# Optimization experiments

Measured on AMD Instinct MI355X. Metric: run time of the kernel, lower is better.

The kernel has to match this reference:

```python
import jax, jax.numpy as jnp
from jax import lax
import numpy as np

D_MODEL = 1024
BATCH = 8
SEQ = 2048
DEPTH = 1
DEC_BATCH = 128
DEC_SEQ = 1

D_MIX = D_MODEL
D_S5 = D_MIX // 2
S5_GROUP = 16
S5_N_GROUPS = D_S5 // S5_GROUP
S5_STATE = 64
D_GDN = D_MIX - D_S5
GDN_HEAD_DIM = 128
GDN_HEADS = D_GDN // GDN_HEAD_DIM
GDN_CONV = 4
GDN_CHUNK = 64
D_FF = 2816
FFN_CONV = 3
NORM_EPS = 1e-6
D_IN = D_S5 + 4 * D_GDN + 2 * GDN_HEADS


def rmsnorm(x, g):
    xf = x.astype(jnp.float32)
    xf = xf * lax.rsqrt(jnp.mean(xf * xf, axis=-1, keepdims=True) + NORM_EPS)
    return (xf * g.astype(jnp.float32)).astype(x.dtype)


def l2norm(x):
    xf = x.astype(jnp.float32)
    return xf * lax.rsqrt(jnp.sum(xf * xf, axis=-1, keepdims=True) + NORM_EPS)


def causal_depthwise_conv(x, buf, w):
    width = w.shape[0]
    seq = x.shape[1]
    xp = jnp.concatenate([buf.astype(x.dtype), x], axis=1)
    y = xp[:, 0:seq] * w[0]
    for j in range(1, width):
        y = y + xp[:, j:j + seq] * w[j]
    return y, xp[:, seq:]


def s5_mixer(u, h0_re, h0_im, a_re, a_im, log_dt, b_re, b_im, c_re, c_im, d, w_glu):
    bsz, seq, _ = u.shape
    uf = u.astype(jnp.float32)
    ug = uf.reshape(bsz, seq, S5_N_GROUPS, S5_GROUP)
    ar = a_re.astype(jnp.float32)
    ai = a_im.astype(jnp.float32)
    dt = jnp.exp(log_dt.astype(jnp.float32))[:, None]
    mag = jnp.exp(ar * dt)
    ab_re = mag * jnp.cos(ai * dt)
    ab_im = mag * jnp.sin(ai * dt)
    den = ar * ar + ai * ai
    p = ab_re - 1.0
    f_re = (p * ar + ab_im * ai) / den
    f_im = (ab_im * ar - p * ai) / den
    bu_re = jnp.einsum('bsgc,gnc->bsgn', ug, b_re.astype(jnp.float32))
    bu_im = jnp.einsum('bsgc,gnc->bsgn', ug, b_im.astype(jnp.float32))
    x_re = f_re * bu_re - f_im * bu_im
    x_im = f_re * bu_im + f_im * bu_re
    h0r = h0_re.astype(jnp.float32)
    h0i = h0_im.astype(jnp.float32)
    x_re = x_re.at[:, 0].add(ab_re * h0r - ab_im * h0i)
    x_im = x_im.at[:, 0].add(ab_re * h0i + ab_im * h0r)
    a_full_re = jnp.broadcast_to(ab_re, x_re.shape)
    a_full_im = jnp.broadcast_to(ab_im, x_im.shape)

    def combine(e1, e2):
        a1r, a1i, b1r, b1i = e1
        a2r, a2i, b2r, b2i = e2
        return (a2r * a1r - a2i * a1i, a2r * a1i + a2i * a1r,
                a2r * b1r - a2i * b1i + b2r, a2r * b1i + a2i * b1r + b2i)

    _, _, h_re, h_im = lax.associative_scan(combine, (a_full_re, a_full_im, x_re, x_im), axis=1)
    y = (jnp.einsum('bsgn,gcn->bsgc', h_re, c_re.astype(jnp.float32))
         - jnp.einsum('bsgn,gcn->bsgc', h_im, c_im.astype(jnp.float32)))
    y = y.reshape(bsz, seq, D_S5) + d.astype(jnp.float32) * uf
    y = jax.nn.gelu(y)
    gl = y @ w_glu.astype(jnp.float32)
    out = gl[..., :D_S5] * jax.nn.sigmoid(gl[..., D_S5:])
    return out.astype(u.dtype), h_re[:, -1], h_im[:, -1]


def gdn_chunked(q, k, v, g, beta, s0):
    bsz, seq = q.shape[0], q.shape[1]
    nc = -(-seq // GDN_CHUNK)
    pad = nc * GDN_CHUNK - seq

    def prep(t):
        t = jnp.pad(t.astype(jnp.float32), [(0, 0), (0, pad)] + [(0, 0)] * (t.ndim - 2))
        t = t.reshape((bsz, nc, GDN_CHUNK) + t.shape[2:])
        return jnp.moveaxis(t, 3, 1)

    q, k, v, g, beta = prep(q), prep(k), prep(v), prep(g), prep(beta)
    dv = v.shape[-1]
    gc = jnp.cumsum(g, axis=-1)
    idx = jnp.arange(GDN_CHUNK)
    causal = idx[:, None] >= idx[None, :]
    strict = idx[:, None] > idx[None, :]
    decay = jnp.exp(jnp.where(causal, gc[..., :, None] - gc[..., None, :], -jnp.inf))
    kb = k * beta[..., None]
    vb = v * beta[..., None]
    lmat = jnp.where(strict, jnp.einsum('bhnid,bhnjd->bhnij', kb, k) * decay, 0.0)
    eye = jnp.eye(GDN_CHUNK, dtype=jnp.float32)
    rhs = jnp.concatenate([vb, kb * jnp.exp(gc)[..., None]], axis=-1)
    sol = lax.linalg.triangular_solve(eye + lmat, rhs, left_side=True, lower=True)
    u_c, w_c = sol[..., :dv], sol[..., dv:]
    attn = jnp.einsum('bhnid,bhnjd->bhnij', q, k) * decay
    qg = q * jnp.exp(gc)[..., None]
    kg = k * jnp.exp(gc[..., -1:] - gc)[..., None]
    glast = jnp.exp(gc[..., -1])
    xs = tuple(jnp.moveaxis(t, 2, 0) for t in (u_c, w_c, attn, qg, kg, glast))

    def step(s, inp):
        uu, ww, aa, qq, kk, gl = inp
        v_new = uu - jnp.einsum('bhcd,bhde->bhce', ww, s)
        o = jnp.einsum('bhcd,bhde->bhce', qq, s) + jnp.einsum('bhij,bhje->bhie', aa, v_new)
        s = s * gl[..., None, None] + jnp.einsum('bhcd,bhce->bhde', kk, v_new)
        return s, o

    s_fin, o = lax.scan(step, s0.astype(jnp.float32), xs)
    o = o.transpose(1, 0, 3, 2, 4).reshape(bsz, nc * GDN_CHUNK, GDN_HEADS, dv)[:, :seq]
    return o, s_fin


def gdn_mixer(qkv, z, beta_raw, a_raw, s0, conv_buf, conv_w, a_log, dt_bias, onorm_g):
    bsz, seq, _ = qkv.shape
    qkv_c, new_buf = causal_depthwise_conv(qkv, conv_buf, conv_w)
    qkv_c = jax.nn.silu(qkv_c)
    q = qkv_c[..., :D_GDN].reshape(bsz, seq, GDN_HEADS, GDN_HEAD_DIM)
    k = qkv_c[..., D_GDN:2 * D_GDN].reshape(bsz, seq, GDN_HEADS, GDN_HEAD_DIM)
    v = qkv_c[..., 2 * D_GDN:].reshape(bsz, seq, GDN_HEADS, GDN_HEAD_DIM)
    q = l2norm(q) * (GDN_HEAD_DIM ** -0.5)
    k = l2norm(k)
    beta = jax.nn.sigmoid(beta_raw.astype(jnp.float32))
    g = -jnp.exp(a_log.astype(jnp.float32)) * jax.nn.softplus(a_raw.astype(jnp.float32) + dt_bias.astype(jnp.float32))
    o, s_fin = gdn_chunked(q, k, v, g, beta, s0)
    zf = z.reshape(bsz, seq, GDN_HEADS, GDN_HEAD_DIM).astype(jnp.float32)
    o = rmsnorm(o, onorm_g) * jax.nn.silu(zf)
    return o.reshape(bsz, seq, D_GDN).astype(qkv.dtype), s_fin, new_buf


def conv_ffn(x, buf, w_up, conv_w, w_down):
    h = x @ w_up
    h, new_buf = causal_depthwise_conv(h, buf, conv_w)
    gate, up = h[..., :D_FF], h[..., D_FF:]
    return (jax.nn.silu(gate) * up) @ w_down, new_buf


def layer(x, s5_re, s5_im, gdn_s, gdn_buf, ffn_buf, norm1_g, w_in, s5_a_re, s5_a_im, s5_log_dt,
          s5_b_re, s5_b_im, s5_c_re, s5_c_im, s5_d, s5_w_glu, gdn_conv_w, gdn_a_log, gdn_dt_bias,
          gdn_onorm_g, w_out, norm2_g, ffn_w_up, ffn_conv_w, ffn_w_down):
    n = rmsnorm(x, norm1_g)
    proj = n @ w_in
    o0 = D_S5
    u_s5 = proj[..., :o0]
    qkv = proj[..., o0:o0 + 3 * D_GDN]
    z = proj[..., o0 + 3 * D_GDN:o0 + 4 * D_GDN]
    beta_raw = proj[..., o0 + 4 * D_GDN:o0 + 4 * D_GDN + GDN_HEADS]
    a_raw = proj[..., o0 + 4 * D_GDN + GDN_HEADS:]
    y_s5, s5_re, s5_im = s5_mixer(u_s5, s5_re, s5_im, s5_a_re, s5_a_im, s5_log_dt,
                                  s5_b_re, s5_b_im, s5_c_re, s5_c_im, s5_d, s5_w_glu)
    y_gdn, gdn_s, gdn_buf = gdn_mixer(qkv, z, beta_raw, a_raw, gdn_s, gdn_buf, gdn_conv_w,
                                      gdn_a_log, gdn_dt_bias, gdn_onorm_g)
    x = x + jnp.concatenate([y_s5, y_gdn], axis=-1) @ w_out
    y_ffn, ffn_buf = conv_ffn(rmsnorm(x, norm2_g), ffn_buf, ffn_w_up, ffn_conv_w, ffn_w_down)
    x = x + y_ffn
    return x, s5_re, s5_im, gdn_s, gdn_buf, ffn_buf


def setup_inputs(seed: int = 0) -> dict:
    key = jax.random.key(seed)
    ks = jax.random.split(key, 32)
    f32 = jnp.float32
    nrm = lambda k, shape, s: jax.random.normal(k, shape, f32) * s
    G, N = S5_N_GROUPS, S5_STATE
    a_im_base = jnp.pi * jnp.arange(N, dtype=f32)
    dt_g = jnp.exp(jax.random.uniform(ks[20], (DEPTH, GDN_HEADS), f32, np.log(1e-3), np.log(1e-1)))
    return {
        'x_prompt': nrm(ks[0], (BATCH, SEQ, D_MODEL), 1.0),
        'x_sample': nrm(ks[1], (DEC_BATCH, DEC_SEQ, D_MODEL), 1.0),
        'state_s5_re': nrm(ks[2], (DEPTH, DEC_BATCH, G, N), 0.5),
        'state_s5_im': nrm(ks[3], (DEPTH, DEC_BATCH, G, N), 0.5),
        'state_gdn': nrm(ks[4], (DEPTH, DEC_BATCH, GDN_HEADS, GDN_HEAD_DIM, GDN_HEAD_DIM), 0.3),
        'state_gdn_conv': nrm(ks[5], (DEPTH, DEC_BATCH, GDN_CONV - 1, 3 * D_GDN), 1.0),
        'state_ffn_conv': nrm(ks[6], (DEPTH, DEC_BATCH, FFN_CONV - 1, 2 * D_FF), 1.0),
        'norm1_g': 1.0 + nrm(ks[7], (DEPTH, D_MODEL), 0.02),
        'w_in': nrm(ks[8], (DEPTH, D_MODEL, D_IN), D_MODEL ** -0.5),
        's5_a_re': -0.5 + nrm(ks[9], (DEPTH, G, N), 0.01),
        's5_a_im': a_im_base + nrm(ks[10], (DEPTH, G, N), 0.01),
        's5_log_dt': jax.random.uniform(ks[11], (DEPTH, G), f32, np.log(1e-3), np.log(1e-1)),
        's5_b_re': nrm(ks[12], (DEPTH, G, N, S5_GROUP), (2 * S5_GROUP) ** -0.5),
        's5_b_im': nrm(ks[13], (DEPTH, G, N, S5_GROUP), (2 * S5_GROUP) ** -0.5),
        's5_c_re': nrm(ks[14], (DEPTH, G, S5_GROUP, N), N ** -0.5),
        's5_c_im': nrm(ks[15], (DEPTH, G, S5_GROUP, N), N ** -0.5),
        's5_d': nrm(ks[16], (DEPTH, D_S5), 0.5),
        's5_w_glu': nrm(ks[17], (DEPTH, D_S5, 2 * D_S5), D_S5 ** -0.5),
        'gdn_conv_w': nrm(ks[18], (DEPTH, GDN_CONV, 3 * D_GDN), GDN_CONV ** -0.5),
        'gdn_a_log': jnp.log(jax.random.uniform(ks[19], (DEPTH, GDN_HEADS), f32, 1.0, 16.0)),
        'gdn_dt_bias': dt_g + jnp.log(-jnp.expm1(-dt_g)),
        'gdn_onorm_g': 1.0 + nrm(ks[21], (DEPTH, GDN_HEAD_DIM), 0.02),
        'w_out': nrm(ks[22], (DEPTH, D_MIX, D_MODEL), D_MIX ** -0.5),
        'norm2_g': 1.0 + nrm(ks[23], (DEPTH, D_MODEL), 0.02),
        'ffn_w_up': nrm(ks[24], (DEPTH, D_MODEL, 2 * D_FF), D_MODEL ** -0.5),
        'ffn_conv_w': nrm(ks[25], (DEPTH, FFN_CONV, 2 * D_FF), FFN_CONV ** -0.5),
        'ffn_w_down': nrm(ks[26], (DEPTH, D_FF, D_MODEL), D_FF ** -0.5),
        'normf_g': 1.0 + nrm(ks[27], (D_MODEL,), 0.02),
    }


def reference(x_prompt, x_sample, state_s5_re, state_s5_im, state_gdn, state_gdn_conv, state_ffn_conv,
              norm1_g, w_in, s5_a_re, s5_a_im, s5_log_dt, s5_b_re, s5_b_im, s5_c_re, s5_c_im, s5_d,
              s5_w_glu, gdn_conv_w, gdn_a_log, gdn_dt_bias, gdn_onorm_g, w_out, norm2_g, ffn_w_up,
              ffn_conv_w, ffn_w_down, normf_g):
    f32 = jnp.float32
    xp, xs = x_prompt, x_sample
    p_new = ([], [], [], [], [])
    s_new = ([], [], [], [], [])
    for l in range(DEPTH):
        lw = (norm1_g[l], w_in[l], s5_a_re[l], s5_a_im[l], s5_log_dt[l], s5_b_re[l], s5_b_im[l],
              s5_c_re[l], s5_c_im[l], s5_d[l], s5_w_glu[l], gdn_conv_w[l], gdn_a_log[l], gdn_dt_bias[l],
# ... rest of the reference not shown
```

## Files before the change

kernel.hip:

```cpp
#include <hip/hip_runtime.h>
#include <hip/hip_cooperative_groups.h>
#include <cstdio>
namespace cg = cooperative_groups;

#ifndef MK_MULTI
#define MK_MULTI 0
#endif

typedef unsigned short bf16_t;
using bf16x8 = __attribute__((ext_vector_type(8))) short;
using f32x4 = __attribute__((ext_vector_type(4))) float;
using u32x4 = __attribute__((ext_vector_type(4))) unsigned;

#define DI __device__ __forceinline__

typedef __bf16 bf16x2_t __attribute__((ext_vector_type(2)));
typedef float f32x2_t __attribute__((ext_vector_type(2)));
DI bf16_t f2bf(float x) { __bf16 h = (__bf16)x; return __builtin_bit_cast(bf16_t, h); }
DI float bf2f(bf16_t b) { return __uint_as_float(((unsigned)b) << 16); }
DI unsigned pack2(float a, float b) { f32x2_t v = {a, b}; bf16x2_t r = __builtin_convertvector(v, bf16x2_t); return __builtin_bit_cast(unsigned, r); }
DI float bflo(unsigned u) { return __uint_as_float(u << 16); }
DI float bfhi(unsigned u) { return __uint_as_float(u & 0xffff0000u); }
DI float sigmoidf_(float x) { return 1.f / (1.f + __expf(-x)); }
DI float siluf_(float x) { return x / (1.f + __expf(-x)); }
DI float geluf_(float x) { float u = 0.7978845608028654f * (x + 0.044715f * x * x * x); float th = 1.f - 2.f / (1.f + __expf(2.f * u)); return 0.5f * x * (1.f + th); }
DI float wave_sum(float v) { for (int o = 32; o > 0; o >>= 1) v += __shfl_xor(v, o); return v; }
DI f32x4 mfma16(bf16x8 a, bf16x8 b, f32x4 c) { return __builtin_amdgcn_mfma_f32_16x16x32_bf16(a, b, c, 0, 0, 0); }

constexpr int NTOK = 16384;
constexpr int MROWS = 16512;
constexpr int NPROJ = 2560;
constexpr int SMEM_BYTES = 57344;

struct Params {
  const float *x_prompt, *x_sample, *st_s5_re, *st_s5_im, *st_gdn, *st_gdn_conv, *st_ffn_conv;
  const float *norm1_g, *w_in, *a_re, *a_im, *log_dt, *b_re, *b_im, *c_re, *c_im, *s5_d, *w_glu;
  const float *gdn_conv_w, *a_log, *dt_bias, *onorm_g, *w_out, *norm2_g, *w_up, *ffn_conv_w, *w_down, *normf_g;
  float *out;
  float *p_s5_re, *p_s5_im, *p_gdn, *p_gdn_conv, *p_ffn_conv, *s_s5_re, *s_s5_im, *s_gdn, *s_gdn_conv, *s_ffn_conv;
  float *ogdn;
  bf16_t *ys5;
  int *ctr; unsigned *bar; float *ba; float *glast; float *sproj;
  bf16_t *WinT, *WgluT, *WoutT, *WupT, *WdnT, *XN, *PROJ, *GDNI, *ACT;
};

DI const float* xin_row(const Params& p, int row) {
  return row < NTOK ? p.x_prompt + (size_t)row * 1024 : p.x_sample + (size_t)(row - NTOK) * 1024;
}

__shared__ int s_item;
DI int fetch_item(int* ctr) {
  __syncthreads();
  if (threadIdx.x == 0) s_item = atomicAdd(ctr, 1);
  __syncthreads();
  return s_item;
}

DI void lds_barrier() { asm volatile("s_waitcnt lgkmcnt(0)\n\ts_barrier" ::: "memory"); }

DI float block_sum(float v, float* red) {
  v = wave_sum(v);
  __syncthreads();
  if ((threadIdx.x & 63) == 0) red[threadIdx.x >> 6] = v;
  __syncthreads();
  return red[0] + red[1] + red[2] + red[3];
}

DI void transpose_item(const float* src, int ldsrc, int srccol0, int k0, bf16_t* dst, int lddst, int r0, float* tl) {
  const int t = threadIdx.x;
  float v[4][8];
  { const int jj = t & 31, kk = t >> 5;
#pragma unroll
    for (int kb = 0; kb < 4; ++kb)
#pragma unroll
      for (int i = 0; i < 8; ++i) v[kb][i] = src[(size_t)(k0 + kb * 64 + kk + 8 * i) * ldsrc + srccol0 + jj]; }
#pragma unroll
  for (int kb = 0; kb < 4; ++kb) {
    { const int jj = t & 31, kk = t >> 5;
#pragma unroll
      for (int i = 0; i < 8; ++i) tl[(kk + 8 * i) * 33 + jj] = v[kb][i]; }
    __syncthreads();
    { const int kk = t & 63, jj = t >> 6;
#pragma unroll
      for (int i = 0; i < 8; ++i) dst[(size_t)(r0 + jj + 4 * i) * lddst + k0 + kb * 64 + kk] = f2bf(tl[kk * 33 + jj + 4 * i]); }
    __syncthreads();
  }
}

DI int perm_col(int r0, int halfoff) {
  const int tt = r0 >> 7, rr = r0 & 127, wn = rr >> 6, half = (rr >> 5) & 1;
  return half * halfoff + tt * 64 + wn * 32;
}

__device__ void phase0(const Params& p, char* smem) {
  float* wt = (float*)smem;
  float* tl = (float*)(smem + 32768);
  for (int i = threadIdx.x; i < 8192; i += 256) { const int k = i >> 3, j = i & 7; wt[j * 1024 + k] = p.w_in[(size_t)k * 2568 + 2560 + j]; }
  __syncthreads();
  for (int i = blockIdx.x * 256 + threadIdx.x; i < 128 * NPROJ / 4; i += gridDim.x * 256) *(float4*)(p.sproj + (size_t)i * 4) = make_float4(0.f, 0.f, 0.f, 0.f);
  constexpr int NT_IN = 320, NT_GLU = 64, NT_OUT = 128, NT_UP = 704, NT_DN = 352;
  constexpr int nT = NT_IN + NT_GLU + NT_OUT + NT_UP + NT_DN;
  constexpr int nRow = MROWS / 8;
  for (int it = blockIdx.x; it < nT + nRow; it += gridDim.x) {
    if (it < nT) {
      int i = it;
      if (i < NT_IN) { const int r0 = (i >> 2) * 32, k0 = (i & 3) * 256; transpose_item(p.w_in, 2568, r0, k0, p.WinT, 1024, r0, tl); continue; }
      i -= NT_IN;
      if (i < NT_GLU) { const int r0 = (i >> 1) * 32, k0 = (i & 1) * 256; transpose_item(p.w_glu, 1024, perm_col(r0, 512), k0, p.WgluT, 512, r0, tl); continue; }
      i -= NT_GLU;
      if (i < NT_OUT) { const int r0 = (i >> 2) * 32, k0 = (i & 3) * 256; transpose_item(p.w_out, 1024, r0, k0, p.WoutT, 1024, r0, tl); continue; }
      i -= NT_OUT;
      if (i < NT_UP) { const int r0 = (i >> 2) * 32, k0 = (i & 3) * 256; transpose_item(p.w_up, 5632, perm_col(r0, 2816), k0, p.WupT, 1024, r0, tl); continue; }
      i -= NT_UP;
      { const int r0 = (i / 11) * 32, k0 = (i % 11) * 256; transpose_item(p.w_down, 1024, r0, k0, p.WdnT, 2816, r0, tl); }
    } else {
      const int lane = threadIdx.x & 63, w = threadIdx.x >> 6;
      float4 v2[2][4];
#pragma unroll
      for (int rr = 0; rr < 2; ++rr) {
        const float* xr = xin_row(p, (it - nT) * 8 + rr * 4 + w);
#pragma unroll
        for (int i = 0; i < 4; ++i) v2[rr][i] = *(const float4*)(xr + i * 256 + lane * 4);
      }
#pragma unroll
      for (int rr = 0; rr < 2; ++rr) {
        const int row = (it - nT) * 8 + rr * 4 + w;
        float4 v[4]; float ss = 0.f;
#pragma unroll
        for (int i = 0; i < 4; ++i) { v[i] = v2[rr][i]; ss += v[i].x * v[i].x + v[i].y * v[i].y + v[i].z * v[i].z + v[i].w * v[i].w; }
        ss = wave_sum(ss);
        const float rstd = rsqrtf(ss * (1.f / 1024.f) + 1e-6f);
        float acc[8];
#pragma unroll
        for (int j = 0; j < 8; ++j) acc[j] = 0.f;
#pragma unroll
        for (int i = 0; i < 4; ++i) {
          const float4 g = *(const float4*)(p.norm1_g + i * 256 + lane * 4);
          v[i].x *= rstd * g.x; v[i].y *= rstd * g.y; v[i].z *= rstd * g.z; v[i].w *= rstd * g.w;
          uint2 pk; pk.x = pack2(v[i].x, v[i].y); pk.y = pack2(v[i].z, v[i].w);
          *(uint2*)(p.XN + (size_t)row * 1024 + i * 256 + lane * 4) = pk;
#pragma unroll
          for (int j = 0; j < 8; ++j) { const float4 wv = *(const float4*)(wt + j * 1024 + i * 256 + lane * 4); acc[j] += v[i].x * wv.x + v[i].y * wv.y + v[i].z * wv.z + v[i].w * wv.w; }
        }
#pragma unroll
        for (int j = 0; j < 8; ++j) acc[j] = wave_sum(acc[j]);
        if (lane == 0) {
          *(float4*)(p.ba + (size_t)row * 8) = make_float4(acc[0], acc[1], acc[2], acc[3]);
          *(float4*)(p.ba + (size_t)row * 8 + 4) = make_float4(acc[4], acc[5], acc[6], acc[7]);
        }
      }
    }
  }
}

template <bool NULLCHK, int PMODE = 0>
DI void gemm_main(const bf16_t* a0, size_t astr, unsigned amask, const bf16_t* b0, size_t bstr, int nk, f32x4 (&acc)[4][4], char* smem) {
  char* As = smem;
  char* Bs = smem + 16384;
  const int t = threadIdx.x, lane = t & 63, w = t >> 6, wm = w >> 1, wn = w & 1, r = lane & 15, q = lane >> 4;
  const u32x4 z4 = u32x4{0u, 0u, 0u, 0u};
  u32x4 ra0[4], rb0[4];
  const int soff = (t >> 3) * 128 + (((t & 7) ^ ((t >> 3) & 7)) * 16);
  const int aoff = (wm * 64 + r) * 128, boff = (wn * 64 + r) * 128;
  const int sw0 = ((q) ^ (r & 7)) * 16, sw1 = ((4 + q) ^ (r & 7)) * 16;
#define G_LOAD(RA, RB, KT) _Pragma("unroll") for (int i = 0; i < 4; ++i) { \
    RA[i] = (!NULLCHK || ((amask >> i) & 1u)) ? *(const u32x4*)(a0 + i * astr + (KT) * 64) : z4; \
    RB[i] = *(const u32x4*)(b0 + i * bstr + (KT) * 64); }
#define G_STORE(RA, RB) _Pragma("unroll") for (int i = 0; i < 4; ++i) { \
    *(u32x4*)(As + soff + i * 4096) = RA[i]; \
    *(u32x4*)(Bs + soff + i * 4096) = RB[i]; }
#define G_COMPUTE() _Pragma("unroll") for (int ks = 0; ks < 2; ++ks) { \
    bf16x8 af[4], bfr[4]; \
    _Pragma("unroll") for (int mi = 0; mi < 4; ++mi) af[mi] = *(const bf16x8*)(As + aoff + mi * 2048 + (ks ? sw1 : sw0)); \
    _Pragma("unroll") for (int ni = 0; ni < 4; ++ni) bfr[ni] = *(const bf16x8*)(Bs + boff + ni * 2048 + (ks ? sw1 : sw0)); \
    __builtin_amdgcn_s_setprio(1); \
    _Pragma("unroll") for (int mi = 0; mi < 4; ++mi) _Pragma("unroll") for (int ni = 0; ni < 4; ++ni) acc[mi][ni] = mfma16(bfr[ni], af[mi], acc[mi][ni]); \
    __builtin_amdgcn_s_setprio(0); }
  G_LOAD(ra0, rb0, 0)
#pragma unroll
  for (int mi = 0; mi < 4; ++mi)
#pragma unroll
    for (int ni = 0; ni < 4; ++ni) acc[mi][ni] = f32x4{0.f, 0.f, 0.f, 0.f};
  for (int kt = 0; kt < nk; ++kt) {
    if (kt == 0) __syncthreads(); else lds_barrier();
    G_STORE(ra0, rb0)
// ... 306 lines not shown
      } else {
#pragma unroll
        for (int cb = 0; cb < 4; ++cb) {
          uint4 pk; pk.x = pack2(val[cb * 8], val[cb * 8 + 1]); pk.y = pack2(val[cb * 8 + 2], val[cb * 8 + 3]); pk.z = pack2(val[cb * 8 + 4], val[cb * 8 + 5]); pk.w = pack2(val[cb * 8 + 6], val[cb * 8 + 7]);
          *(uint4*)(Vs + row * 128 + seg * 32 + cb * 8) = pk;
        }
      }
    }
  }
  __syncthreads();
  f32x4 kk[4], qk[4];
  {
    bf16x8 ak[4], aq[4];
    const int rowA = w * 16 + r;
#pragma unroll
    for (int ks = 0; ks < 4; ++ks) { const int phys = (ks * 4 + q) ^ r; ak[ks] = *(const bf16x8*)(Kn + rowA * 128 + phys * 8); aq[ks] = *(const bf16x8*)(Qn + rowA * 128 + phys * 8); }
#pragma unroll
    for (int nt = 0; nt < 4; ++nt) {
      kk[nt] = f32x4{0.f, 0.f, 0.f, 0.f}; qk[nt] = f32x4{0.f, 0.f, 0.f, 0.f};
      if (nt <= w) {
        const int rowB = nt * 16 + r;
#pragma unroll
        for (int ks = 0; ks < 4; ++ks) {
          const int phys = (ks * 4 + q) ^ r;
          const bf16x8 bb = *(const bf16x8*)(Kn + rowB * 128 + phys * 8);
          kk[nt] = mfma16(ak[ks], bb, kk[nt]); qk[nt] = mfma16(aq[ks], bb, qk[nt]);
        }
      }
    }
  }
  __syncthreads();
#pragma unroll
  for (int nt = 0; nt < 4; ++nt)
#pragma unroll
    for (int j = 0; j < 4; ++j) {
      const int i = w * 16 + q * 4 + j, jc = nt * 16 + r;
      const float dec = __expf(fminf(gcs[i] - gcs[jc], 0.f));
      Lm[i * 64 + jc] = (i > jc) ? bts[i] * kk[nt][j] * dec : 0.f;
      gi[32768 + i * 64 + jc] = f2bf((i >= jc) ? qk[nt][j] * dec : 0.f);
    }
  __syncthreads();
  {
    float sol[64];
    const bool isv = t < 128;
    const int kc = t - 128;
    if (isv) {
#pragma unroll
      for (int i = 0; i < 64; ++i) { sol[i] = bf2f(Vs[i * 128 + t]) * bts[i]; if ((i & 7) == 7) __builtin_amdgcn_sched_barrier(0); }
    } else {
#pragma unroll
      for (int i = 0; i < 64; ++i) { sol[i] = bf2f(Kn[i * 128 + (((kc >> 3) ^ (i & 15)) * 8) + (kc & 7)]) * bts[i] * egs[i]; if ((i & 7) == 7) __builtin_amdgcn_sched_barrier(0); }
    }
    __builtin_amdgcn_sched_barrier(0);
#pragma unroll
    for (int i = 1; i < 64; ++i) {
      float a = sol[i];
#pragma unroll
      for (int jb = 0; jb < (i + 3) / 4; ++jb) {
        const float4 l = *(const float4*)(Lm + i * 64 + jb * 4);
        if (jb * 4 + 0 < i) a -= l.x * sol[jb * 4 + 0];
        if (jb * 4 + 1 < i) a -= l.y * sol[jb * 4 + 1];
        if (jb * 4 + 2 < i) a -= l.z * sol[jb * 4 + 2];
        if (jb * 4 + 3 < i) a -= l.w * sol[jb * 4 + 3];
      }
      sol[i] = a;
      __builtin_amdgcn_sched_barrier(0);
    }
    bf16_t* go = gi + t + (isv ? 0 : 8192 - 128);
#pragma unroll
    for (int i = 0; i < 64; ++i) { go[i * 128] = f2bf(sol[i]); if ((i & 7) == 7) __builtin_amdgcn_sched_barrier(0); }
  }
  if (t == 0) p.glast[item] = egs[63];
}

__device__ void gdn_decode_item(const Params& p, int item, char* smem) {
  const int h = item & 3, s = item >> 2; const size_t row = NTOK + s;
  float* qs = (float*)smem; float* ks = qs + 128; float* vs = ks + 128; float* part = vs + 128; float* red = part + 512;
  const int t = threadIdx.x;
  __syncthreads();
  float cv[3] = {0.f, 0.f, 0.f};
  if (t < 128) {
#pragma unroll
    for (int X = 0; X < 3; ++X) {
      const int col = X * 512 + h * 128 + t;
      const float* buf = p.st_gdn_conv + (size_t)s * 3 * 1536 + col;
      const float b0 = buf[0], b1 = buf[1536], b2 = buf[3072];
      const float nw = p.sproj[(size_t)s * NPROJ + 512 + col];
      const float* cw = p.gdn_conv_w + col;
      const float a = b0 * cw[0] + b1 * cw[1536] + b2 * cw[3072] + nw * cw[4608];
      cv[X] = siluf_(a);
      float* ob = p.s_gdn_conv + (size_t)s * 3 * 1536 + col;
      ob[0] = b1; ob[1536] = b2; ob[3072] = nw;
    }
  }
  const float sq = block_sum(cv[0] * cv[0], red), sk = block_sum(cv[1] * cv[1], red);
  const float qn = cv[0] * rsqrtf(sq + 1e-6f) * 0.08838834764831845f, kn = cv[1] * rsqrtf(sk + 1e-6f);
  const float qk = block_sum(qn * kn, red);
  if (t < 128) { qs[t] = qn; ks[t] = kn; vs[t] = cv[2]; }
  const float beta = sigmoidf_(p.ba[row * 8 + h]);
  const float xx = p.ba[row * 8 + 4 + h] + p.dt_bias[h];
  const float eg = expf(-expf(p.a_log[h]) * (fmaxf(xx, 0.f) + log1pf(expf(-fabsf(xx)))));
  __syncthreads();
  const int e = t & 127, dh = t >> 7;
  const size_t soff = ((size_t)(s * 4 + h) * 128 + dh * 64) * 128 + e;
  const float* S0 = p.st_gdn + soff;
  float sr[64]; float kS = 0.f, qS = 0.f;
#pragma unroll
  for (int d = 0; d < 64; ++d) { sr[d] = S0[(size_t)d * 128]; kS += ks[dh * 64 + d] * sr[d]; qS += qs[dh * 64 + d] * sr[d]; }
  part[dh * 128 + e] = kS; part[256 + dh * 128 + e] = qS;
  __syncthreads();
  kS = part[e] + part[128 + e]; qS = part[256 + e] + part[384 + e];
  const float vn = beta * (vs[e] - eg * kS);
  const float o = eg * qS + qk * vn;
  float* S1 = p.s_gdn + soff;
#pragma unroll
  for (int d = 0; d < 64; ++d) S1[(size_t)d * 128] = sr[d] * eg + ks[dh * 64 + d] * vn;
  const float so = block_sum(dh == 0 ? o * o : 0.f, red);
  if (dh == 0) {
    const float z = p.sproj[(size_t)s * NPROJ + 2048 + h * 128 + e];
    p.XN[row * 1024 + 512 + h * 128 + e] = f2bf(o * rsqrtf(so * (1.f / 128.f) + 1e-6f) * p.onorm_g[e] * siluf_(z));
  }
  __syncthreads();
}

#ifndef REP_MASK
#define REP_MASK 15
#endif
template <int MASK>
DI void phase2(const Params& p, char* smem, int cofs) {
  constexpr int N_S5 = 256, N_PREP = 1024, N_SDEC = 128;
  for (;;) {
    int it = fetch_item(p.ctr + 2 + cofs);
    if (it >= N_S5 + N_PREP + N_SDEC) break;
    if (it < N_S5) { if (MASK & 1) s5_scan_item(p, it, smem); continue; }
    it -= N_S5;
    if (it < N_PREP) { if (MASK & 2) gdn_prep_item(p, it, smem); continue; }
    it -= N_PREP;
    if (MASK & 8) s5_decode_item(p, it, smem);
  }
}

__device__ void gdn_seq_item(const Params& p, int item, char* smem) {
  const int sl = item & 3, h = (item >> 2) & 3, b = item >> 4;
  bf16_t* ST = (bf16_t*)smem;
  bf16_t* VT = (bf16_t*)(smem + 8704);
  const int t = threadIdx.x, lane = t & 63, w = t >> 6, r = lane & 15, q = lane >> 4;
  __syncthreads();
  for (int i = t; i < 32 * 136; i += 256) ST[i] = 0;
  f32x4 sacc[2][2];
#pragma unroll
  for (int mi = 0; mi < 2; ++mi)
#pragma unroll
    for (int ni = 0; ni < 2; ++ni) sacc[mi][ni] = f32x4{0.f, 0.f, 0.f, 0.f};
  bf16x8 W0[4], Q0[4], A0[2], K0[2][2], A1[2], K1[2][2];
  unsigned U0[2][4]; float g0;
  const bf16_t* gbase = p.GDNI + (size_t)((b * 4 + h) * 32) * 36864;
  const float* glb = p.glast + (b * 4 + h) * 32;
#define SEQ_LOAD_WQU(S, C) { \
    const bf16_t* gi_ = gbase + (size_t)(C) * 36864; \
    _Pragma("unroll") for (int ks = 0; ks < 4; ++ks) { \
      W##S[ks] = *(const bf16x8*)(gi_ + 8192 + (w * 16 + r) * 128 + ks * 32 + q * 8); \
      Q##S[ks] = *(const bf16x8*)(gi_ + 16384 + (w * 16 + r) * 128 + ks * 32 + q * 8); } \
    _Pragma("unroll") for (int ni = 0; ni < 2; ++ni) _Pragma("unroll") for (int j = 0; j < 4; ++j) \
      U##S[ni][j] = (unsigned)gi_[(w * 16 + q * 4 + j) * 128 + sl * 32 + ni * 16 + r]; \
    g##S = glb[(C)]; }
#define SEQ_LOAD_AK(S, C) { \
    const bf16_t* gi_ = gbase + (size_t)(C) * 36864; \
    _Pragma("unroll") for (int k2 = 0; k2 < 2; ++k2) { \
      A##S[k2] = *(const bf16x8*)(gi_ + 32768 + (w * 16 + r) * 64 + k2 * 32 + q * 8); \
      _Pragma("unroll") for (int mi = 0; mi < 2; ++mi) K##S[mi][k2] = *(const bf16x8*)(gi_ + 24576 + ((2 * w + mi) * 16 + r) * 64 + k2 * 32 + q * 8); } }
#define SEQ_CHUNK(S, T, C) { \
    f32x4 vacc[2], oacc[2]; \
    _Pragma("unroll") for (int ni = 0; ni < 2; ++ni) { vacc[ni] = f32x4{0.f, 0.f, 0.f, 0.f}; oacc[ni] = f32x4{0.f, 0.f, 0.f, 0.f}; } \
    _Pragma("unroll") for (int ks = 0; ks < 4; ++ks) { \
      _Pragma("unroll") for (int ni = 0; ni < 2; ++ni) { \
        const bf16x8 bs = *(const bf16x8*)(ST + (ni * 16 + r) * 136 + ks * 32 + q * 8); \
        vacc[ni] = mfma16(W0[ks], bs, vacc[ni]); oacc[ni] = mfma16(bs, Q0[ks], oacc[ni]); } } \
    _Pragma("unroll") for (int ni = 0; ni < 2; ++ni) { \
      float vn[4]; \
      _Pragma("unroll") for (int j = 0; j < 4; ++j) vn[j] = __uint_as_float(U0[ni][j] << 16) - vacc[ni][j]; \
      uint2 pk; pk.x = pack2(vn[0], vn[1]); pk.y = pack2(vn[2], vn[3]); \
      *(uint2*)(VT + (ni * 16 + r) * 72 + w * 16 + q * 4) = pk; } \
    const float gl = g0; \
    __builtin_amdgcn_sched_barrier(0); \
    if ((C) + 1 < 32) { SEQ_LOAD_WQU(0, (C) + 1) SEQ_LOAD_AK(T, (C) + 1) } \
    __builtin_amdgcn_sched_barrier(0); \
    lds_barrier(); \
    bf16x8 bv[2][2]; \
    _Pragma("unroll") for (int ni = 0; ni < 2; ++ni) _Pragma("unroll") for (int k2 = 0; k2 < 2; ++k2) bv[ni][k2] = *(const bf16x8*)(VT + (ni * 16 + r) * 72 + k2 * 32 + q * 8); \
    _Pragma("unroll") for (int k2 = 0; k2 < 2; ++k2) _Pragma("unroll") for (int ni = 0; ni < 2; ++ni) oacc[ni] = mfma16(bv[ni][k2], A##S[k2], oacc[ni]); \
    _Pragma("unroll") for (int mi = 0; mi < 2; ++mi) { \
      _Pragma("unroll") for (int ni = 0; ni < 2; ++ni) sacc[mi][ni] *= gl; \
      _Pragma("unroll") for (int k2 = 0; k2 < 2; ++k2) _Pragma("unroll") for (int ni = 0; ni < 2; ++ni) sacc[mi][ni] = mfma16(K##S[mi][k2], bv[ni][k2], sacc[mi][ni]); } \
    __builtin_amdgcn_sched_barrier(0); \
    __builtin_amdgcn_sched_barrier(0); \
    _Pragma("unroll") for (int ni = 0; ni < 2; ++ni) { \
      float4 o; o.x = oacc[ni][0]; o.y = oacc[ni][1]; o.z = oacc[ni][2]; o.w = oacc[ni][3]; \
      *(float4*)(p.ogdn + ((size_t)b * 2048 + (C) * 64 + w * 16 + r) * 512 + h * 128 + sl * 32 + ni * 16 + q * 4) = o; } \
    _Pragma("unroll") for (int mi = 0; mi < 2; ++mi) _Pragma("unroll") for (int ni = 0; ni < 2; ++ni) { \
      uint2 pk; pk.x = pack2(sacc[mi][ni][0], sacc[mi][ni][1]); pk.y = pack2(sacc[mi][ni][2], sacc[mi][ni][3]); \
      *(uint2*)(ST + (ni * 16 + r) * 136 + (2 * w + mi) * 16 + q * 4) = pk; } \
    lds_barrier(); }
  SEQ_LOAD_WQU(0, 0)
  SEQ_LOAD_AK(0, 0)
  __syncthreads();
  for (int c = 0; c < 32; c += 2) {
    SEQ_CHUNK(0, 1, c)
    SEQ_CHUNK(1, 0, c + 1)
  }
#undef SEQ_LOAD_WQU
#undef SEQ_LOAD_AK
#undef SEQ_CHUNK
#pragma unroll
  for (int mi = 0; mi < 2; ++mi)
#pragma unroll
    for (int ni = 0; ni < 2; ++ni)
#pragma unroll
      for (int j = 0; j < 4; ++j)
        p.p_gdn[((size_t)(b * 4 + h) * 128 + (2 * w + mi) * 16 + q * 4 + j) * 128 + sl * 32 + ni * 16 + r] = sacc[mi][ni][j];
}

__device__ void glu_tile(const Params& p, int idx, char* smem) {
  const int mt = idx >> 3, nt = idx & 7;
  f32x4 acc[4][4];
  gemm_std(p.ys5, 512, mt * 128, p.WgluT, 512, nt * 128, 8, acc, smem);
  EPI_COORDS
#pragma unroll
  for (int mi = 0; mi < 4; ++mi)
#pragma unroll
    for (int ni = 0; ni < 2; ++ni) {
      const int row = mt * 128 + wm * 64 + mi * 16 + r, col = nt * 64 + wn * 32 + ni * 16 + q * 4;
      float o[4];
#pragma unroll
      for (int j = 0; j < 4; ++j) o[j] = acc[mi][ni][j] * sigmoidf_(acc[mi][ni + 2][j]);
      uint2 pk; pk.x = pack2(o[0], o[1]); pk.y = pack2(o[2], o[3]);
      *(uint2*)(p.XN + (size_t)row * 1024 + col) = pk;
    }
}

template <int MASK>
DI void phase3(const Params& p, char* smem, int cofs) {
  constexpr int N_SEQ = 128, N_GLU = 129 * 8, N_GDEC = 512;
  for (;;) {
    int it = fetch_item(p.ctr + 3 + cofs);
    if (it >= N_SEQ + N_GLU + N_GDEC) break;
    if (it < N_SEQ) { if (MASK & 1) gdn_seq_item(p, it, smem); }
    else if (it < N_SEQ + N_GLU) { if (MASK & 2) glu_tile(p, it - N_SEQ, smem); }
    else { if (MASK & 2) gdn_decode_item(p, it - N_SEQ - N_GLU, smem); }
  }
}

__device__ void phase4(const Params& p) {
  const int lane = threadIdx.x & 63, w = threadIdx.x >> 6;
  for (int i = blockIdx.x * 256 + threadIdx.x; i < 128 * 1024 / 4; i += gridDim.x * 256)
    *(float4*)(p.out + (size_t)NTOK * 1024 + (size_t)i * 4) = *(const float4*)(p.x_sample + (size_t)i * 4);
  for (int it = blockIdx.x; it < NTOK / 4; it += gridDim.x) {
    const size_t row = (size_t)it * 4 + w;
    const float* op = p.ogdn + row * 512 + lane * 8;
    const float4 o0 = *(const float4*)op, o1 = *(const float4*)(op + 4);
    float ss = o0.x * o0.x + o0.y * o0.y + o0.z * o0.z + o0.w * o0.w + o1.x * o1.x + o1.y * o1.y + o1.z * o1.z + o1.w * o1.w;
    ss += __shfl_xor(ss, 1); ss += __shfl_xor(ss, 2); ss += __shfl_xor(ss, 4); ss += __shfl_xor(ss, 8);
    const float rs = rsqrtf(ss * (1.f / 128.f) + 1e-6f);
    const uint4 zr = *(const uint4*)(p.PROJ + row * NPROJ + 2048 + lane * 8);
    const float* gp = p.onorm_g + (lane & 15) * 8;
    const float4 g0 = *(const float4*)gp, g1 = *(const float4*)(gp + 4);
    uint4 pk;
    pk.x = pack2(o0.x * rs * g0.x * siluf_(bflo(zr.x)), o0.y * rs * g0.y * siluf_(bfhi(zr.x)));
    pk.y = pack2(o0.z * rs * g0.z * siluf_(bflo(zr.y)), o0.w * rs * g0.w * siluf_(bfhi(zr.y)));
    pk.z = pack2(o1.x * rs * g1.x * siluf_(bflo(zr.z)), o1.y * rs * g1.y * siluf_(bfhi(zr.z)));
    pk.w = pack2(o1.z * rs * g1.z * siluf_(bflo(zr.w)), o1.w * rs * g1.w * siluf_(bfhi(zr.w)));
    *(uint4*)(p.XN + row * 1024 + 512 + lane * 8) = pk;
  }
}

__device__ void phase5(const Params& p, char* smem, int vb) {
  for (int step = 0;; ++step) {
    int mt, nt; bool valid;
    if (!get_tile(vb, step, 128, 8, 8, mt, nt, valid)) break;
    if (!valid) continue;
    f32x4 acc[4][4];
    gemm_std(p.XN, 1024, mt * 128, p.WoutT, 1024, nt * 128, 16, acc, smem);
    EPI_COORDS
#pragma unroll
    for (int mi = 0; mi < 4; ++mi) {
      const int row = mt * 128 + wm * 64 + mi * 16 + r;
      const float* xr = xin_row(p, row);
      float4 xv[4];
#pragma unroll
      for (int ni = 0; ni < 4; ++ni) xv[ni] = *(const float4*)(xr + nt * 128 + wn * 64 + ni * 16 + q * 4);
#pragma unroll
      for (int ni = 0; ni < 4; ++ni) {
        float4 o; o.x = xv[ni].x + acc[mi][ni][0]; o.y = xv[ni].y + acc[mi][ni][1]; o.z = xv[ni].z + acc[mi][ni][2]; o.w = xv[ni].w + acc[mi][ni][3];
        *(float4*)(p.out + (size_t)row * 1024 + nt * 128 + wn * 64 + ni * 16 + q * 4) = o;
      }
    }
  }
  if (vb < 32) sample_splitk_task(p.out + (size_t)NTOK * 1024, 1024, p.XN, 1024, p.WoutT, 1024, vb & 7, vb >> 3, smem);
}

__device__ void phase_norm(const Params& p, bool final_) {
  const int lane = threadIdx.x & 63, w = threadIdx.x >> 6;
  const float* gw = final_ ? p.normf_g : p.norm2_g;
  float4 g[4];
#pragma unroll
  for (int i = 0; i < 4; ++i) g[i] = *(const float4*)(gw + i * 256 + lane * 4);
  for (int it = blockIdx.x; it < MROWS / 8; it += gridDim.x) {
    float4 v[2][4];
#pragma unroll
    for (int rr = 0; rr < 2; ++rr)
#pragma unroll
      for (int i = 0; i < 4; ++i) v[rr][i] = *(const float4*)(p.out + ((size_t)it * 8 + rr * 4 + w) * 1024 + i * 256 + lane * 4);
#pragma unroll
    for (int rr = 0; rr < 2; ++rr) {
      const size_t row = (size_t)it * 8 + rr * 4 + w;
      float* xr = p.out + row * 1024;
      float ss = 0.f;
#pragma unroll
      for (int i = 0; i < 4; ++i) ss += v[rr][i].x * v[rr][i].x + v[rr][i].y * v[rr][i].y + v[rr][i].z * v[rr][i].z + v[rr][i].w * v[rr][i].w;
      ss = wave_sum(ss);
      const float rstd = rsqrtf(ss * (1.f / 1024.f) + 1e-6f);
#pragma unroll
      for (int i = 0; i < 4; ++i) {
        float4 o; o.x = v[rr][i].x * rstd * g[i].x; o.y = v[rr][i].y * rstd * g[i].y; o.z = v[rr][i].z * rstd * g[i].z; o.w = v[rr][i].w * rstd * g[i].w;
        if (final_) *(float4*)(xr + i * 256 + lane * 4) = o;
        else { uint2 pk; pk.x = pack2(o.x, o.y); pk.y = pack2(o.z, o.w); *(uint2*)(p.XN + row * 1024 + i * 256 + lane * 4) = pk; }
      }
    }
  }
}

__device__ void phase7(const Params& p, char* smem, int vb) {
  constexpr int NT = 44, MT = 137;
  float* hl = (float*)smem;
  for (int step = 0;; ++step) {
    int mt, nt;
    if (!get_tile_strip(vb, step, MT, NT, 4, mt, nt)) break;
    const bool samp = mt == 136;
    const int bb = mt / 17, ii = mt % 17;
    f32x4 acc[4][4];
    {
      const int t = threadIdx.x;
      unsigned amask = 0;
      long arow0;
      if (samp) { arow0 = NTOK + (t >> 3); amask = 0xfu; }
      else {
        arow0 = (long)bb * 2048 + 126 * ii - 2 + (t >> 3);
#pragma unroll
        for (int i = 0; i < 4; ++i) { const int tok = 126 * ii - 2 + (t >> 3) + 32 * i; if (tok >= 0 && tok < 2048) amask |= 1u << i; }
      }
      const bf16_t* a0 = p.XN + arow0 * 1024 + (t & 7) * 8;
      const bf16_t* b0 = p.WupT + (size_t)(nt * 128 + (t >> 3)) * 1024 + (t & 7) * 8;
      gemm_main<true>(a0, (size_t)32 * 1024, amask, b0, (size_t)32 * 1024, 16, acc, smem);
    }
    EPI_COORDS
    const int jj = t & 31, rg = t >> 5;
#pragma unroll
    for (int hh = 0; hh < 2; ++hh) {
      __syncthreads();
      if (wn == hh) {
#pragma unroll
        for (int mi = 0; mi < 4; ++mi)
#pragma unroll
          for (int ni = 0; ni < 4; ++ni)
#pragma unroll
            for (int j = 0; j < 4; ++j) hl[(wm * 64 + mi * 16 + r) * 64 + ni * 16 + q * 4 + j] = acc[mi][ni][j];
      }
      __syncthreads();
      const int colg = nt * 64 + hh * 32 + jj;
      const float cg0 = p.ffn_conv_w[colg], cg1 = p.ffn_conv_w[5632 + colg], cg2 = p.ffn_conv_w[2 * 5632 + colg];
      const float cu0 = p.ffn_conv_w[2816 + colg], cu1 = p.ffn_conv_w[5632 + 2816 + colg], cu2 = p.ffn_conv_w[2 * 5632 + 2816 + colg];
      if (samp) {
#pragma unroll 2
        for (int rr = 0; rr < 16; ++rr) {
          const int s = rg * 16 + rr;
          const float* sb = p.st_ffn_conv + (size_t)s * 2 * 5632;
          const float g0 = sb[colg], g1 = sb[5632 + colg], u0 = sb[2816 + colg], u1 = sb[5632 + 2816 + colg];
          const float hg = hl[s * 64 + jj], hu = hl[s * 64 + 32 + jj];
          const float gate = g0 * cg0 + g1 * cg1 + hg * cg2, up = u0 * cu0 + u1 * cu1 + hu * cu2;
          p.ACT[(size_t)(NTOK + s) * 2816 + colg] = f2bf(siluf_(gate) * up);
          float* ob = p.s_ffn_conv + (size_t)s * 2 * 5632;
          ob[colg] = g1; ob[2816 + colg] = u1; ob[5632 + colg] = hg; ob[5632 + 2816 + colg] = hu;
        }
      } else {
#pragma unroll 2
        for (int rr = 0; rr < 16; ++rr) {
          const int rowt = rg * 16 + rr;
          const int tok = 126 * ii - 2 + rowt;
          if (rowt >= 2 && tok < 2048) {
            const float gate = hl[(rowt - 2) * 64 + jj] * cg0 + hl[(rowt - 1) * 64 + jj] * cg1 + hl[rowt * 64 + jj] * cg2;
            const float up = hl[(rowt - 2) * 64 + 32 + jj] * cu0 + hl[(rowt - 1) * 64 + 32 + jj] * cu1 + hl[rowt * 64 + 32 + jj] * cu2;
            p.ACT[((size_t)bb * 2048 + tok) * 2816 + colg] = f2bf(siluf_(gate) * up);
            if (tok >= 2046) {
              float* ob = p.p_ffn_conv + (size_t)(bb * 2 + (tok - 2046)) * 5632;
              ob[colg] = hl[rowt * 64 + jj]; ob[2816 + colg] = hl[rowt * 64 + 32 + jj];
            }
          }
        }
      }
    }
  }
}

__device__ void phase8(const Params& p, char* smem, int vb) {
  for (int step = 0;; ++step) {
    int mt, nt; bool valid;
    if (!get_tile(vb, step, 128, 8, 8, mt, nt, valid)) break;
    if (!valid) continue;
    f32x4 acc[4][4];
    gemm_std(p.ACT, 2816, mt * 128, p.WdnT, 2816, nt * 128, 44, acc, smem);
    EPI_COORDS
#pragma unroll
    for (int mi = 0; mi < 4; ++mi) {
      float* orow = p.out + (size_t)(mt * 128 + wm * 64 + mi * 16 + r) * 1024 + nt * 128 + wn * 64 + q * 4;
      float4 xv[4];
#pragma unroll
      for (int ni = 0; ni < 4; ++ni) xv[ni] = *(const float4*)(orow + ni * 16);
#pragma unroll
      for (int ni = 0; ni < 4; ++ni) {
        float4 o; o.x = xv[ni].x + acc[mi][ni][0]; o.y = xv[ni].y + acc[mi][ni][1]; o.z = xv[ni].z + acc[mi][ni][2]; o.w = xv[ni].w + acc[mi][ni][3];
        *(float4*)(orow + ni * 16) = o;
      }
    }
  }
  if (vb < 88) sample_splitk_task(p.out + (size_t)NTOK * 1024, 1024, p.ACT, 2816, p.WdnT, 2816, vb & 7, vb >> 3, smem);
}

template <int PH>
DI void run_phase(const Params& p, char* smem, int vb, int cofs = 0) {
  if (PH == 0) phase0(p, smem);
  else if (PH == 1) { if (cofs) phase1<REP_MODE + 10 * 0>(p, smem, vb); else phase1<0>(p, smem, vb); }
  else if (PH == 2) { if (cofs) phase2<REP_MASK>(p, smem, cofs); else phase2<15>(p, smem, 0); }
  else if (PH == 3) { if (cofs) phase3<(REP_MASK & 3)>(p, smem, cofs); else phase3<3>(p, smem, 0); }
  else if (PH == 4) phase4(p);
  else if (PH == 5) phase5(p, smem, vb);
  else if (PH == 6) phase_norm(p, false);
  else if (PH == 7) phase7(p, smem, vb);
  else if (PH == 8) phase8(p, smem, vb);
  else phase_norm(p, true);
}

template <int PH>
__global__ void __launch_bounds__(256, 2) phase_kernel(Params p) {
  __shared__ __attribute__((aligned(16))) char smem[SMEM_BYTES];
  run_phase<PH>(p, smem, blockIdx.x);
}


#define XB_TMO      128
#define XB_XCNT(j)  (256  + 64 * (j))
#define XB_XSUB(j)  (1280 + 64 * (j))
#define XB_XGEN(j)  (2304 + 64 * (j))
#define XB_TOP      3328
#define XB_TOPGEN   3392
#define XCD_BAR_WORDS 3456
#define XB_SPIN_CAP (1u << 18)
#define LAS __attribute__((address_space(3)))
DI unsigned xb_ld(unsigned* p) { return __hip_atomic_load(p, __ATOMIC_RELAXED, __HIP_MEMORY_SCOPE_AGENT); }
DI unsigned xb_add(unsigned* p, unsigned v) { return __hip_atomic_fetch_add(p, v, __ATOMIC_RELAXED, __HIP_MEMORY_SCOPE_AGENT); }
DI unsigned xb_xcc_id() { return (unsigned)__builtin_amdgcn_s_getreg((3 << 11) | 20) & 0xFu; }
#define XB_SPIN(cond, bar) do { unsigned _sp = 0; while (cond) { __builtin_amdgcn_s_sleep(1); \
    if ((++_sp & 255u) == 0u) { if (xb_ld(&(bar)[XB_TMO])) break; if (_sp > XB_SPIN_CAP) { atomicAdd(&(bar)[XB_TMO], 1u); break; } } } } while (0)
struct XcdBarrier { unsigned* bar; unsigned x; volatile LAS unsigned* st; };
DI XcdBarrier xcd_barrier_post(unsigned* bar, volatile LAS unsigned* st) {
  XcdBarrier b; b.bar = bar; b.x = xb_xcc_id(); b.st = st;
  if (threadIdx.x == 0) (void)xb_add(&bar[XB_XCNT(b.x)], 1u);
  return b;
}
DI void xcd_barrier_complete(unsigned* bar, unsigned x, unsigned& nloc, unsigned& nx) {
  const unsigned G = gridDim.x * gridDim.y * gridDim.z;
  unsigned sum, cnt, mine, sp = 0u;
  for (;;) {
    sum = 0u; cnt = 0u; mine = 0u;
#pragma unroll
    for (unsigned j = 0; j < 16; ++j) { const unsigned c = xb_ld(&bar[XB_XCNT(j)]); sum += c; cnt += (c > 0u) ? 1u : 0u; mine = (j == x) ? c : mine; }
    if (sum == G) break;
    __builtin_amdgcn_s_sleep(1);
    if ((++sp & 255u) == 0u) { if (xb_ld(&bar[XB_TMO])) break; if (sp > XB_SPIN_CAP) { atomicAdd(&bar[XB_TMO], 1u); break; } }
  }
  nloc = mine > 0u ? mine : 1u; nx = cnt > 0u ? cnt : 1u;
}
DI void xcd_barrier(const XcdBarrier& b) {
  asm volatile("s_waitcnt vmcnt(0)" ::: "memory");
  __syncthreads();
  if (threadIdx.x == 0) {
    unsigned* bar = b.bar;
    __builtin_amdgcn_s_waitcnt(0);
    unsigned nloc = b.st[0], nx = b.st[1];
    if (nloc == 0u) { xcd_barrier_complete(bar, b.x, nloc, nx); b.st[0] = nloc; b.st[1] = nx; }
    const unsigned old = xb_add(&bar[XB_XSUB(b.x)], 1u);
    const unsigned gen = old / nloc;
    if (old + 1u == (gen + 1u) * nloc) {
      __builtin_amdgcn_fence(__ATOMIC_RELEASE, "agent");
      asm volatile("s_waitcnt vmcnt(0)" ::: "memory");
      const unsigned og = xb_add(&bar[XB_TOP], 1u);
      const unsigned tg = og / nx;
      if (og + 1u == (tg + 1u) * nx) xb_add(&bar[XB_TOPGEN], 1u);
      else XB_SPIN(xb_ld(&bar[XB_TOPGEN]) == tg, bar);
      __builtin_amdgcn_fence(__ATOMIC_ACQUIRE, "agent");
      xb_add(&bar[XB_XGEN(b.x)], 1u);
      asm volatile("s_waitcnt vmcnt(0)" ::: "memory");
    } else {
      XB_SPIN(xb_ld(&bar[XB_XGEN(b.x)]) == gen, bar);
      __builtin_amdgcn_fence(__ATOMIC_ACQUIRE, "agent");
      asm volatile("s_waitcnt vmcnt(0)" ::: "memory");
    }
  }
  __syncthreads();
}

__shared__ int s_vb;
__shared__ uint4 xb_words;
__global__ void __launch_bounds__(256, 2) fwd_megakernel(Params p) {
  __shared__ __attribute__((aligned(16))) char smem[SMEM_BYTES];
  if (p.bar == nullptr) cg::this_grid().sync();
  if (threadIdx.x == 0) xb_words = make_uint4(0u, 0u, 0u, 0u);
  __syncthreads();
  XcdBarrier xb = xcd_barrier_post(p.bar, (volatile LAS unsigned*)&xb_words);
  int xloc = 0;
  if (threadIdx.x == 0) xloc = atomicAdd(p.ctr + 16 + (int)(xb.x & 7u), 1);
  run_phase<0>(p, smem, blockIdx.x); xcd_barrier(xb);
#if defined(REP_PHASE) && REP_PHASE == 0
  run_phase<0>(p, smem, blockIdx.x); xcd_barrier(xb);
#endif
  if (threadIdx.x == 0) {
    bool even = (gridDim.x & 7) == 0;
    for (int i = 0; i < 8; ++i) even = even && (__hip_atomic_load(p.ctr + 16 + i, __ATOMIC_RELAXED, __HIP_MEMORY_SCOPE_AGENT) == (int)(gridDim.x >> 3));
    s_vb = even ? xloc * 8 + (int)(xb.x & 7u) : (int)blockIdx.x;
  }
  __syncthreads();
  const int vb = s_vb;
  run_phase<1>(p, smem, vb); xcd_barrier(xb);
#if defined(REP_PHASE) && REP_PHASE == 1
  run_phase<1>(p, smem, vb, 8); xcd_barrier(xb);
#endif
  run_phase<2>(p, smem, vb); xcd_barrier(xb);
#if defined(REP_PHASE) && REP_PHASE == 2
  run_phase<2>(p, smem, vb, 8); xcd_barrier(xb);
#endif
  run_phase<3>(p, smem, vb); xcd_barrier(xb);
#if defined(REP_PHASE) && REP_PHASE == 3
  run_phase<3>(p, smem, vb, 8); xcd_barrier(xb);
#endif
  run_phase<4>(p, smem, vb); xcd_barrier(xb);
#if defined(REP_PHASE) && REP_PHASE == 4
  run_phase<4>(p, smem, vb, 8); xcd_barrier(xb);
#endif
  run_phase<5>(p, smem, vb); xcd_barrier(xb);
#if defined(REP_PHASE) && REP_PHASE == 5
  run_phase<5>(p, smem, vb, 8); xcd_barrier(xb);
// ... 85 lines not shown
```

Before: 1.243 ms.

## Widen FFN conv epilogue to paired columns and defer GDN A/K prefetch

The up-projection epilogue now stages the whole 128-row by 128-column accumulator tile in LDS once, with a padded stride, instead of in two halves. Each thread then handles two adjacent columns, using float2 loads and stores and packed bf16 writes, and carries the conv window across rows in registers rather than re-reading LDS. The GDN sequential kernel drops the double-buffered A/K register set and reloads A/K after the state-update MFMAs, which cuts register pressure at the cost of less prefetch lead. Shared memory per block grows, which may reduce occupancy.

```diff
diff --git a/kernel.hip b/kernel.hip
--- a/kernel.hip
+++ b/kernel.hip
@@ -30,7 +30,7 @@
 constexpr int NTOK = 16384;
 constexpr int MROWS = 16512;
 constexpr int NPROJ = 2560;
-constexpr int SMEM_BYTES = 57344;
+constexpr int SMEM_BYTES = 67584;
 
 struct Params {
   const float *x_prompt, *x_sample, *st_s5_re, *st_s5_im, *st_gdn, *st_gdn_conv, *st_ffn_conv;
@@ -643,7 +643,7 @@
   for (int mi = 0; mi < 2; ++mi)
 #pragma unroll
     for (int ni = 0; ni < 2; ++ni) sacc[mi][ni] = f32x4{0.f, 0.f, 0.f, 0.f};
-  bf16x8 W0[4], Q0[4], A0[2], K0[2][2], A1[2], K1[2][2];
+  bf16x8 W0[4], Q0[4], A0[2], K0[2][2];
   unsigned U0[2][4]; float g0;
   const bf16_t* gbase = p.GDNI + (size_t)((b * 4 + h) * 32) * 36864;
   const float* glb = p.glast + (b * 4 + h) * 32;
@@ -660,7 +660,7 @@
     _Pragma("unroll") for (int k2 = 0; k2 < 2; ++k2) { \
       A##S[k2] = *(const bf16x8*)(gi_ + 32768 + (w * 16 + r) * 64 + k2 * 32 + q * 8); \
       _Pragma("unroll") for (int mi = 0; mi < 2; ++mi) K##S[mi][k2] = *(const bf16x8*)(gi_ + 24576 + ((2 * w + mi) * 16 + r) * 64 + k2 * 32 + q * 8); } }
-#define SEQ_CHUNK(S, T, C) { \
+#define SEQ_CHUNK(S, C) { \
     f32x4 vacc[2], oacc[2]; \
     _Pragma("unroll") for (int ni = 0; ni < 2; ++ni) { vacc[ni] = f32x4{0.f, 0.f, 0.f, 0.f}; oacc[ni] = f32x4{0.f, 0.f, 0.f, 0.f}; } \
     _Pragma("unroll") for (int ks = 0; ks < 4; ++ks) { \
@@ -674,16 +674,17 @@
       *(uint2*)(VT + (ni * 16 + r) * 72 + w * 16 + q * 4) = pk; } \
     const float gl = g0; \
     __builtin_amdgcn_sched_barrier(0); \
-    if ((C) + 1 < 32) { SEQ_LOAD_WQU(0, (C) + 1) SEQ_LOAD_AK(T, (C) + 1) } \
+    if ((C) + 1 < 32) SEQ_LOAD_WQU(0, (C) + 1) \
     __builtin_amdgcn_sched_barrier(0); \
     lds_barrier(); \
     bf16x8 bv[2][2]; \
     _Pragma("unroll") for (int ni = 0; ni < 2; ++ni) _Pragma("unroll") for (int k2 = 0; k2 < 2; ++k2) bv[ni][k2] = *(const bf16x8*)(VT + (ni * 16 + r) * 72 + k2 * 32 + q * 8); \
-    _Pragma("unroll") for (int k2 = 0; k2 < 2; ++k2) _Pragma("unroll") for (int ni = 0; ni < 2; ++ni) oacc[ni] = mfma16(bv[ni][k2], A##S[k2], oacc[ni]); \
+    _Pragma("unroll") for (int k2 = 0; k2 < 2; ++k2) _Pragma("unroll") for (int ni = 0; ni < 2; ++ni) oacc[ni] = mfma16(bv[ni][k2], A0[k2], oacc[ni]); \
     _Pragma("unroll") for (int mi = 0; mi < 2; ++mi) { \
       _Pragma("unroll") for (int ni = 0; ni < 2; ++ni) sacc[mi][ni] *= gl; \
-      _Pragma("unroll") for (int k2 = 0; k2 < 2; ++k2) _Pragma("unroll") for (int ni = 0; ni < 2; ++ni) sacc[mi][ni] = mfma16(K##S[mi][k2], bv[ni][k2], sacc[mi][ni]); } \
+      _Pragma("unroll") for (int k2 = 0; k2 < 2; ++k2) _Pragma("unroll") for (int ni = 0; ni < 2; ++ni) sacc[mi][ni] = mfma16(K0[mi][k2], bv[ni][k2], sacc[mi][ni]); } \
     __builtin_amdgcn_sched_barrier(0); \
+    if ((C) + 1 < 32) SEQ_LOAD_AK(0, (C) + 1) \
     __builtin_amdgcn_sched_barrier(0); \
     _Pragma("unroll") for (int ni = 0; ni < 2; ++ni) { \
       float4 o; o.x = oacc[ni][0]; o.y = oacc[ni][1]; o.z = oacc[ni][2]; o.w = oacc[ni][3]; \
@@ -696,8 +697,8 @@
   SEQ_LOAD_AK(0, 0)
   __syncthreads();
   for (int c = 0; c < 32; c += 2) {
-    SEQ_CHUNK(0, 1, c)
-    SEQ_CHUNK(1, 0, c + 1)
+    SEQ_CHUNK(0, c)
+    SEQ_CHUNK(1, c + 1)
   }
 #undef SEQ_LOAD_WQU
 #undef SEQ_LOAD_AK
@@ -844,48 +845,55 @@
       gemm_main<true>(a0, (size_t)32 * 1024, amask, b0, (size_t)32 * 1024, 16, acc, smem);
     }
     EPI_COORDS
-    const int jj = t & 31, rg = t >> 5;
-#pragma unroll
-    for (int hh = 0; hh < 2; ++hh) {
-      __syncthreads();
-      if (wn == hh) {
-#pragma unroll
-        for (int mi = 0; mi < 4; ++mi)
-#pragma unroll
-          for (int ni = 0; ni < 4; ++ni)
-#pragma unroll
-            for (int j = 0; j < 4; ++j) hl[(wm * 64 + mi * 16 + r) * 64 + ni * 16 + q * 4 + j] = acc[mi][ni][j];
-      }
-      __syncthreads();
-      const int colg = nt * 64 + hh * 32 + jj;
-      const float cg0 = p.ffn_conv_w[colg], cg1 = p.ffn_conv_w[5632 + colg], cg2 = p.ffn_conv_w[2 * 5632 + colg];
-      const float cu0 = p.ffn_conv_w[2816 + colg], cu1 = p.ffn_conv_w[5632 + 2816 + colg], cu2 = p.ffn_conv_w[2 * 5632 + 2816 + colg];
+    __syncthreads();
+#pragma unroll
+    for (int mi = 0; mi < 4; ++mi)
+#pragma unroll
+      for (int ni = 0; ni < 4; ++ni)
+#pragma unroll
+        for (int j = 0; j < 4; ++j) hl[(wm * 64 + mi * 16 + r) * 132 + wn * 64 + ni * 16 + q * 4 + j] = acc[mi][ni][j];
+    __syncthreads();
+    {
+      const int jp = t & 31, rbase = (t >> 5) * 16;
+      const int hsel = jp >> 4, lc = hsel * 64 + 2 * (jp & 15);
+      const int colp = nt * 64 + hsel * 32 + 2 * (jp & 15);
+      const float2 wg0 = *(const float2*)(p.ffn_conv_w + colp), wg1 = *(const float2*)(p.ffn_conv_w + 5632 + colp), wg2 = *(const float2*)(p.ffn_conv_w + 2 * 5632 + colp);
+      const float2 wu0 = *(const float2*)(p.ffn_conv_w + 2816 + colp), wu1 = *(const float2*)(p.ffn_conv_w + 5632 + 2816 + colp), wu2 = *(const float2*)(p.ffn_conv_w + 2 * 5632 + 2816 + colp);
       if (samp) {
 #pragma unroll 2
         for (int rr = 0; rr < 16; ++rr) {
-          const int s = rg * 16 + rr;
-          const float* sb = p.st_ffn_conv + (size_t)s * 2 * 5632;
-          const float g0 = sb[colg], g1 = sb[5632 + colg], u0 = sb[2816 + colg], u1 = sb[5632 + 2816 + colg];
-          const float hg = hl[s * 64 + jj], hu = hl[s * 64 + 32 + jj];
-          const float gate = g0 * cg0 + g1 * cg1 + hg * cg2, up = u0 * cu0 + u1 * cu1 + hu * cu2;
-          p.ACT[(size_t)(NTOK + s) * 2816 + colg] = f2bf(siluf_(gate) * up);
-          float* ob = p.s_ffn_conv + (size_t)s * 2 * 5632;
-          ob[colg] = g1; ob[2816 + colg] = u1; ob[5632 + colg] = hg; ob[5632 + 2816 + colg] = hu;
+          const int sidx = rbase + rr;
+          const float* sb = p.st_ffn_conv + (size_t)sidx * 2 * 5632;
+          const float2 g0 = *(const float2*)(sb + colp), g1 = *(const float2*)(sb + 5632 + colp), u0 = *(const float2*)(sb + 2816 + colp), u1 = *(const float2*)(sb + 5632 + 2816 + colp);
+          const float2 hg = *(const float2*)(hl + sidx * 132 + lc), hu = *(const float2*)(hl + sidx * 132 + lc + 32);
+          const float ga = g0.x * wg0.x + g1.x * wg1.x + hg.x * wg2.x, gb = g0.y * wg0.y + g1.y * wg1.y + hg.y * wg2.y;
+          const float ua = u0.x * wu0.x + u1.x * wu1.x + hu.x * wu2.x, ub = u0.y * wu0.y + u1.y * wu1.y + hu.y * wu2.y;
+          *(unsigned*)(p.ACT + (size_t)(NTOK + sidx) * 2816 + colp) = pack2(siluf_(ga) * ua, siluf_(gb) * ub);
+          float* ob = p.s_ffn_conv + (size_t)sidx * 2 * 5632;
+          *(float2*)(ob + colp) = g1; *(float2*)(ob + 2816 + colp) = u1; *(float2*)(ob + 5632 + colp) = hg; *(float2*)(ob + 5632 + 2816 + colp) = hu;
         }
       } else {
-#pragma unroll 2
+        float2 ga = make_float2(0.f, 0.f), gb = ga, ua = ga, ub = ga;
+        if (rbase >= 2) {
+          ga = *(const float2*)(hl + (rbase - 2) * 132 + lc); gb = *(const float2*)(hl + (rbase - 1) * 132 + lc);
+          ua = *(const float2*)(hl + (rbase - 2) * 132 + lc + 32); ub = *(const float2*)(hl + (rbase - 1) * 132 + lc + 32);
+        }
+#pragma unroll 4
         for (int rr = 0; rr < 16; ++rr) {
-          const int rowt = rg * 16 + rr;
+          const int rowt = rbase + rr;
           const int tok = 126 * ii - 2 + rowt;
+          float2 gc = *(const float2*)(hl + rowt * 132 + lc), uc = *(const float2*)(hl + rowt * 132 + lc + 32);
+          if (tok < 0) { gc = make_float2(0.f, 0.f); uc = gc; }
           if (rowt >= 2 && tok < 2048) {
-            const float gate = hl[(rowt - 2) * 64 + jj] * cg0 + hl[(rowt - 1) * 64 + jj] * cg1 + hl[rowt * 64 + jj] * cg2;
-            const float up = hl[(rowt - 2) * 64 + 32 + jj] * cu0 + hl[(rowt - 1) * 64 + 32 + jj] * cu1 + hl[rowt * 64 + 32 + jj] * cu2;
-            p.ACT[((size_t)bb * 2048 + tok) * 2816 + colg] = f2bf(siluf_(gate) * up);
+            const float g0 = ga.x * wg0.x + gb.x * wg1.x + gc.x * wg2.x, g1 = ga.y * wg0.y + gb.y * wg1.y + gc.y * wg2.y;
+            const float u0 = ua.x * wu0.x + ub.x * wu1.x + uc.x * wu2.x, u1 = ua.y * wu0.y + ub.y * wu1.y + uc.y * wu2.y;
+            *(unsigned*)(p.ACT + ((size_t)bb * 2048 + tok) * 2816 + colp) = pack2(siluf_(g0) * u0, siluf_(g1) * u1);
             if (tok >= 2046) {
               float* ob = p.p_ffn_conv + (size_t)(bb * 2 + (tok - 2046)) * 5632;
-              ob[colg] = hl[rowt * 64 + jj]; ob[2816 + colg] = hl[rowt * 64 + 32 + jj];
+              *(float2*)(ob + colp) = gc; *(float2*)(ob + 2816 + colp) = uc;
             }
           }
+          ga = gb; gb = gc; ua = ub; ub = uc;
         }
       }
     }
```

Result: faster. 1.180 ms (-5.1%).
